# Performance work log

Measured on AMD Instinct MI355X. Metric: run time of the kernel, lower is better.

Reference implementation:

```python
"""Hybrid streaming-encoder trunk: DEPTH layers of parallel head-group token mixing plus a squared-ReLU MLP.

Each layer (pre-RMSNorm, plain residual adds):
  h = x + W_out( GroupRMSNorm( concat[ A(n), B(n), C(n) ] ) ),   n = RMSNorm(x)
  y = h + W_down( relu(W_up RMSNorm(h))^2 )
where one combined input projection of n is split column-wise into
  A: chunked attention (8 heads x 64) over own chunk + 8 previous chunks of 64 frames,
     learned per-head bias indexed by clipped relative distance
  B: short gated convolution (256 ch): Bg * causal_depthwise_conv3(Cg * xh)
  C: gMLP spatial gating (256 ch, 4 groups): u * (tril(W_s) LN(v) + b) in blocks of 128 positions
A final RMSNorm is applied after the last layer.

Inputs:  x (BATCH, SEQ, D_MODEL) float32 plus per-layer parameters stacked on a leading DEPTH axis.
Output:  (BATCH, SEQ, D_MODEL).
"""
import jax, jax.numpy as jnp
from jax import lax
import numpy as np

D_MODEL = 1024
BATCH = 2
SEQ = 16384
DEPTH = 4

CHUNK = 64
LEFT_CHUNKS = 8
BAND = (LEFT_CHUNKS + 1) * CHUNK
ATT_HEAD_DIM = 64
ATT_HEADS = D_MODEL // 128
ATT_WIDTH = ATT_HEADS * ATT_HEAD_DIM
REL_CLIP = 128
CONV_CH = D_MODEL // 4
CONV_K = 3
SG_WIDTH = D_MODEL // 4
SG_GROUPS = 4
SG_GROUP_DIM = SG_WIDTH // SG_GROUPS
SG_BLOCK = 128
GROUP_DIM = 64
MIX_WIDTH = ATT_WIDTH + CONV_CH + SG_WIDTH
N_GROUPS = MIX_WIDTH // GROUP_DIM
IN_WIDTH = 3 * ATT_WIDTH + 3 * CONV_CH + 2 * SG_WIDTH
D_FF = 4 * D_MODEL
EPS = 1e-6


def rms_norm(x, g):
    xf = x.astype(jnp.float32)
    y = xf * lax.rsqrt(jnp.mean(xf * xf, axis=-1, keepdims=True) + EPS)
    return (y * g.astype(jnp.float32)).astype(x.dtype)


def layer_norm(x, g, b):
    xf = x.astype(jnp.float32)
    mu = jnp.mean(xf, axis=-1, keepdims=True)
    var = jnp.mean(jnp.square(xf - mu), axis=-1, keepdims=True)
    y = (xf - mu) * lax.rsqrt(var + EPS)
    return (y * g.astype(jnp.float32) + b.astype(jnp.float32)).astype(x.dtype)


def chunked_rel_attention(q, k, v, rel_bias):
    b, s, h, dh = q.shape
    n_c = s // CHUNK
    qc = q.reshape(b, n_c, CHUNK, h, dh)
    pad = ((0, 0), (LEFT_CHUNKS, 0), (0, 0), (0, 0), (0, 0))
    kp = jnp.pad(k.reshape(b, n_c, CHUNK, h, dh), pad)
    vp = jnp.pad(v.reshape(b, n_c, CHUNK, h, dh), pad)
    kb = jnp.stack([kp[:, j:j + n_c] for j in range(LEFT_CHUNKS + 1)], axis=2).reshape(b, n_c, BAND, h, dh)
    vb = jnp.stack([vp[:, j:j + n_c] for j in range(LEFT_CHUNKS + 1)], axis=2).reshape(b, n_c, BAND, h, dh)
    rel = jnp.arange(CHUNK)[:, None] + LEFT_CHUNKS * CHUNK - jnp.arange(BAND)[None, :]
    idx = jnp.clip(rel, -REL_CLIP, REL_CLIP) + REL_CLIP
    bias = rel_bias.astype(jnp.float32)[:, idx]
    key_chunk = jnp.arange(n_c)[:, None] - LEFT_CHUNKS + jnp.arange(BAND)[None, :] // CHUNK
    valid = key_chunk >= 0
    scores = jnp.einsum('bnqhd,bnkhd->bnhqk', qc, kb).astype(jnp.float32) * (dh ** -0.5)
    scores = scores + bias[None, None]
    scores = jnp.where(valid[None, :, None, None, :], scores, jnp.float32(-1e30))
    p = jax.nn.softmax(scores, axis=-1).astype(v.dtype)
    out = jnp.einsum('bnhqk,bnkhd->bnqhd', p, vb)
    return out.reshape(b, s, h * dh)


def gated_short_conv(bg, cg, xh, conv_w):
    z = cg * xh
    s = z.shape[1]
    zp = jnp.pad(z, ((0, 0), (CONV_K - 1, 0), (0, 0)))
    y = sum(zp[:, j:j + s] * conv_w[j] for j in range(CONV_K))
    return bg * y


def spatial_gating(u, v, ln_g, ln_b, sg_w, sg_b):
    b, s, _ = u.shape
    u = jax.nn.gelu(u, approximate=False)
    v = layer_norm(jax.nn.gelu(v, approximate=False), ln_g, ln_b)
    vb = v.reshape(b, s // SG_BLOCK, SG_BLOCK, SG_GROUPS, SG_GROUP_DIM)
    mask = jnp.tril(jnp.ones((SG_BLOCK, SG_BLOCK), dtype=sg_w.dtype))
    ws = sg_w * mask[None]
    mixed = jnp.einsum('gts,bnsgc->bntgc', ws, vb) + sg_b.T[None, None, :, :, None]
    return u * mixed.reshape(b, s, SG_WIDTH)


def setup_inputs(seed: int = 0) -> dict:
    key = jax.random.key(seed)
    ks = jax.random.split(key, 16)
    f32 = jnp.float32
    nrm = lambda k, shp, sc: jax.random.normal(k, shp, f32) * sc
    return {
        "x": nrm(ks[0], (BATCH, SEQ, D_MODEL), 1.0),
        "mix_norm_g": 1.0 + nrm(ks[1], (DEPTH, D_MODEL), 0.02),
        "w_in": nrm(ks[2], (DEPTH, D_MODEL, IN_WIDTH), D_MODEL ** -0.5),
        "rel_bias": nrm(ks[3], (DEPTH, ATT_HEADS, 2 * REL_CLIP + 1), 0.1),
        "conv_w": nrm(ks[4], (DEPTH, CONV_K, CONV_CH), CONV_K ** -0.5),
        "sg_ln_g": 1.0 + nrm(ks[5], (DEPTH, SG_WIDTH), 0.02),
        "sg_ln_b": nrm(ks[6], (DEPTH, SG_WIDTH), 0.02),
        "sg_w": nrm(ks[7], (DEPTH, SG_GROUPS, SG_BLOCK, SG_BLOCK), 0.5 * SG_BLOCK ** -0.5),
        "sg_b": 1.0 + nrm(ks[8], (DEPTH, SG_GROUPS, SG_BLOCK), 0.02),
        "group_norm_g": 1.0 + nrm(ks[9], (DEPTH, MIX_WIDTH), 0.02),
        "w_out": nrm(ks[10], (DEPTH, MIX_WIDTH, D_MODEL), 0.5 * MIX_WIDTH ** -0.5),
        "mlp_norm_g": 1.0 + nrm(ks[11], (DEPTH, D_MODEL), 0.02),
        "w_up": nrm(ks[12], (DEPTH, D_MODEL, D_FF), D_MODEL ** -0.5),
        "w_down": nrm(ks[13], (DEPTH, D_FF, D_MODEL), 0.5 * D_FF ** -0.5),
        "final_norm_g": 1.0 + nrm(ks[14], (D_MODEL,), 0.02),
    }


def reference(x, mix_norm_g, w_in, rel_bias, conv_w, sg_ln_g, sg_ln_b, sg_w, sg_b,
              group_norm_g, w_out, mlp_norm_g, w_up, w_down, final_norm_g):
    b, s, _ = x.shape
    cuts = np.cumsum([ATT_WIDTH, ATT_WIDTH, ATT_WIDTH, CONV_CH, CONV_CH, CONV_CH, SG_WIDTH])
    for l in range(DEPTH):
        n = rms_norm(x, mix_norm_g[l])
        proj = jnp.einsum('bsd,de->bse', n, w_in[l])
        q, k, v, bg, cg, xh, su, sv = jnp.split(proj, cuts, axis=-1)
        shp = (b, s, ATT_HEADS, ATT_HEAD_DIM)
        y_a = chunked_rel_attention(q.reshape(shp), k.reshape(shp), v.reshape(shp), rel_bias[l])
        y_b = gated_short_conv(bg, cg, xh, conv_w[l])
        y_c = spatial_gating(su, sv, sg_ln_g[l], sg_ln_b[l], sg_w[l], sg_b[l])
        mixed = jnp.concatenate([y_a, y_b, y_c], axis=-1)
        g = group_norm_g[l].reshape(N_GROUPS, GROUP_DIM)
        mixed = rms_norm(mixed.reshape(b, s, N_GROUPS, GROUP_DIM), g).reshape(b, s, MIX_WIDTH)
        x = x + jnp.einsum('bse,ed->bsd', mixed, w_out[l])
        hdn = jnp.einsum('bsd,df->bsf', rms_norm(x, mlp_norm_g[l]), w_up[l])
        hdn = jnp.square(jax.nn.relu(hdn))
        x = x + jnp.einsum('bsf,fd->bsd', hdn, w_down[l])
    return rms_norm(x, final_norm_g)
```

## Files before the change

kernel.hip:

```cpp
#include <hip/hip_runtime.h>
#include <hip/hip_cooperative_groups.h>
#include <cstdio>
#include <cstdint>
namespace cg = cooperative_groups;
namespace pg8 {
#define PG8_LAS __attribute__((address_space(3)))
typedef unsigned short bf16_t;
typedef short bf16x8 __attribute__((ext_vector_type(8)));
typedef float f32x4 __attribute__((ext_vector_type(4)));
typedef unsigned u32x4 __attribute__((ext_vector_type(4)));
constexpr int BM = 256, BK = 64, HALF = 128, HTB = HALF * BK * 2  , STAGE_BYTES = 8 * HTB, NXCD = 8, WGM = 8;

__host__ __device__ __forceinline__ int lds_byte(int r, int c) { const int st = (r >> 4) * 2 + (c >> 5), rr = r & 15, cc = c & 31, ob = rr * 64 + cc * 2; return st * 1024 + (ob ^ (((ob >> 9) & 1) << 5)); }
__host__ __device__ __forceinline__ void stage_rc(int b, int& R, int& C) { const int st = b / 1024, sb = b % 1024, swz = sb ^ (((sb >> 9) & 1) << 5); R = (st >> 1) * 16 + swz / 64; C = (st & 1) * 32 + (swz % 64) / 2; }
__host__ __device__ __forceinline__ int perm32(int rho) { const int n = rho >> 4, i = rho & 15; return 8 * (i >> 2) + 4 * n + (i & 3); }

struct Unit { int pm, pn; };
struct Gemm { const bf16_t* A; const bf16_t* Bt; int M, N, K; };

struct StaticOrder {
    int nM, nN, nwg, G, c;
    __host__ __device__ void init(int M, int N, int G_, int c_) { nM = M / BM; nN = N / BM; nwg = nM * nN; G = G_; c = c_; }
    __host__ __device__ bool next(int i, Unit& u) const {
        const long L = (long)i * G + c; if (L >= nwg) return false;
        int wgid = (int)L; { const int q = nwg / NXCD, r = nwg % NXCD, xcd = wgid % NXCD, off = wgid / NXCD; wgid = (xcd < r ? xcd * (q + 1) : r * (q + 1) + (xcd - r) * q) + off; }
        const int nig = WGM * nN, gid = wgid / nig, fm = gid * WGM, gsz = (nM - fm) < WGM ? (nM - fm) : WGM;
        u.pm = fm + ((wgid % nig) % gsz); u.pn = (wgid % nig) / gsz; return true;
    }
    __device__ __forceinline__ void a_ready(const Unit&) const {}
    __device__ __forceinline__ void done(const Unit&) const {}
};

__device__ __forceinline__ unsigned cvt_pk_bf16(float lo, float hi) { unsigned r; asm volatile("v_cvt_pk_bf16_f32 %0, %1, %2" : "=v"(r) : "v"(lo), "v"(hi)); return r; }
typedef float f32x2 __attribute__((ext_vector_type(2)));
__device__ __forceinline__ f32x2 gelu_pk(f32x2 v) {
    const f32x2 av = __builtin_elementwise_abs(v), d = av * 0.2316418882f + 1.0f;
    f32x2 t; t.x = __builtin_amdgcn_rcpf(d.x); t.y = __builtin_amdgcn_rcpf(d.y);
    f32x2 q = t * 0.5307027145f + (-0.7265760135f); q = q * t + 0.7107068705f; q = q * t + (-0.142248368f); q = q * t + 0.127414796f; q = q * t;
    const f32x2 s = (v * v) * (-0.72134752044f);
    f32x2 e; e.x = __builtin_amdgcn_exp2f(s.x); e.y = __builtin_amdgcn_exp2f(s.y);
    const f32x2 m = v * (q * e), r = v - m;
    f32x2 o; o.x = v.x < 0.f ? m.x : r.x; o.y = v.y < 0.f ? m.y : r.y; return o;
}


typedef unsigned u32x2 __attribute__((ext_vector_type(2)));
typedef __bf16 bf16x2_t __attribute__((ext_vector_type(2)));
__device__ __forceinline__ unsigned cvtpk(float lo, float hi) { f32x2 v = {lo, hi}; bf16x2_t b = __builtin_convertvector(v, bf16x2_t); return __builtin_bit_cast(unsigned, b); }
constexpr float RMS_EPS = 1e-6f;
__device__ __forceinline__ float row_rstd(const char* rec) {
    const f32x4* p = (const f32x4*)rec;
    const f32x4 a = p[0], b = p[1], c = p[2], d = p[3];
    const f32x4 s = (a + b) + (c + d);
    const float t = (s[0] + s[1]) + (s[2] + s[3]);
    return __builtin_amdgcn_rsqf(t * (1.0f / 1024.0f) + RMS_EPS);
}
template <int MODE, int LDC> struct EpiAct {
    static constexpr bool PERM = true, AFTER_DRAIN = false;
    bf16_t* O; const float* ss; float qscale;
    __device__ __forceinline__ void operator()(const f32x4 (&acc)[2][2][4][2], const Unit& u, int wr, int wc, int fr, int fq) const {
        const int rl = wr * 64 + fr;
        unsigned ooff = (unsigned)(rl * LDC + wc * 32 + 8 * fq) * 2u, soff = (unsigned)rl * 64u;
        asm volatile("" : "+v"(ooff), "+v"(soff));
        char* obase = (char*)O + ((size_t)u.pm * BM * LDC + (size_t)u.pn * BM) * 2;
        const char* sbase = (const char*)ss + (size_t)u.pm * BM * 64;
        const float sc = (MODE == 0 && u.pn < 2) ? qscale : 1.0f; const bool act = (MODE == 0 && u.pn >= 9);
#pragma unroll
        for (int ai = 0; ai < 2; ++ai)
#pragma unroll
            for (int m = 0; m < 4; ++m) { const int ro = ai * HALF + m * 16; const float rs = row_rstd(sbase + soff + ro * 64) * sc; char* rowp = obase + ooff + (size_t)ro * LDC * 2;
#pragma unroll
                for (int bj = 0; bj < 2; ++bj) { f32x4 v0 = acc[ai][bj][m][0] * rs, v1 = acc[ai][bj][m][1] * rs;
                    if (MODE == 0) { if (act) { f32x2 a = gelu_pk((f32x2){v0[0], v0[1]}), b = gelu_pk((f32x2){v0[2], v0[3]}), c = gelu_pk((f32x2){v1[0], v1[1]}), d = gelu_pk((f32x2){v1[2], v1[3]});
                        v0 = (f32x4){a.x, a.y, b.x, b.y}; v1 = (f32x4){c.x, c.y, d.x, d.y}; } }
                    else { v0 = __builtin_elementwise_max(v0, (f32x4){0.f, 0.f, 0.f, 0.f}); v1 = __builtin_elementwise_max(v1, (f32x4){0.f, 0.f, 0.f, 0.f}); v0 = v0 * v0; v1 = v1 * v1; }
                    u32x4 w; w.x = cvtpk(v0[0], v0[1]); w.y = cvtpk(v0[2], v0[3]); w.z = cvtpk(v1[0], v1[1]); w.w = cvtpk(v1[2], v1[3]);
                    *(u32x4*)(rowp + bj * HALF * 2) = w; } }
    }
};
struct EpiRes {
    static constexpr bool PERM = false, AFTER_DRAIN = false;
    const float* base; float* out; bf16_t* xb; float* ss;
    __device__ __forceinline__ void operator()(const f32x4 (&acc)[2][2][4][2], const Unit& u, int wr, int wc, int fr, int fq) const {
        const int rl = wr * 64 + fr;
        unsigned eoff = (unsigned)(rl * 1024 + wc * 32 + 4 * fq), soff = (unsigned)(rl * 16 + wc) * 4u;
        asm volatile("" : "+v"(eoff), "+v"(soff));
        const size_t tile = (size_t)u.pm * BM * 1024 + (size_t)u.pn * BM;
        const char* bbase = (const char*)(base + tile); char* obase = (char*)(out + tile); char* xbase = (char*)(xb + tile);
        char* sbase = (char*)ss + (size_t)u.pm * BM * 64 + u.pn * 16;
#pragma unroll
        for (int ai = 0; ai < 2; ++ai)
#pragma unroll
            for (int m = 0; m < 4; ++m) { const int ro = ai * HALF + m * 16; float q = 0.f;
#pragma unroll
                for (int bj = 0; bj < 2; ++bj)
#pragma unroll
                    for (int n = 0; n < 2; ++n) { const unsigned e = eoff + ro * 1024 + bj * HALF + n * 16;
                        const f32x4 b = *(const f32x4*)(bbase + (size_t)e * 4); const f32x4 o = b + acc[ai][bj][m][n];
                        *(f32x4*)(obase + (size_t)e * 4) = o; u32x2 w; w.x = cvtpk(o[0], o[1]); w.y = cvtpk(o[2], o[3]); *(u32x2*)(xbase + (size_t)e * 2) = w;
                        q += (o[0] * o[0] + o[1] * o[1]) + (o[2] * o[2] + o[3] * o[3]); }
                q += __shfl_xor(q, 16); q += __shfl_xor(q, 32);
                if (fq == 0) *(float*)(sbase + soff + ro * 64) = q; }
    }
};
template <class Epi, class Sched, bool ALIGN_EPI = false, bool SP2 = false>
__device__ __forceinline__ void gemm_phase(PG8_LAS unsigned char* lds, const Gemm g, const Sched& S, const Epi& E) {
    int tid_ = threadIdx.x; asm volatile("" : "+v"(tid_));
    const int tid = tid_, wid = __builtin_amdgcn_readfirstlane(tid >> 6), lane = tid & 63, wr = wid >> 2, wc = wid & 3, fr = lane & 15, fq = lane >> 4;
    const int K = g.K, nt = K / BK;
    unsigned voffA[2], voffB[2];
#pragma unroll
    for (int i = 0; i < 2; ++i) { int R, C; stage_rc(tid * 16 + i * 8192, R, C); const int Rb = Epi::PERM ? ((R & ~31) + perm32(R & 31)) : R;
        voffA[i] = (unsigned)(R * K + C) * 2u; voffB[i] = (unsigned)(Rb * K + C) * 2u; }
    const size_t kstep = (size_t)(BK * 2);
    const size_t hstep = (size_t)HALF * K * 2;
    const size_t tstep = 2 * hstep;
    const unsigned ldsw = (unsigned)wid * 1024u;
    const int aoff = lds_byte(wr * 64 + fr, fq * 8), boff = lds_byte(wc * 32 + fr, fq * 8);
#define PG8_SA(b, h) (((b) * 2 + (h)) * HTB)
#define PG8_SB(b, h) ((4 + (b) * 2 + (h)) * HTB)
#define PG8_STAGE(bufoff, gbase, voff) do { _Pragma("unroll") for (int _i = 0; _i < 2; ++_i) \
        __builtin_amdgcn_global_load_lds((const unsigned*)((const char*)(gbase) + (voff)[_i]), (PG8_LAS unsigned*)(lds + (bufoff) + ldsw + _i * 8192), 16, 0, 0); } while (0)
#define PG8_LDA(dst, b, h) do { _Pragma("unroll") for (int m = 0; m < 4; ++m) _Pragma("unroll") for (int k = 0; k < 2; ++k) dst[m][k] = *(const PG8_LAS bf16x8*)(lds + PG8_SA(b, h) + aoff + m * 2048 + k * 1024); } while (0)
#define PG8_LDB(dst, b, h) do { _Pragma("unroll") for (int n = 0; n < 2; ++n) _Pragma("unroll") for (int k = 0; k < 2; ++k) dst[n][k] = *(const PG8_LAS bf16x8*)(lds + PG8_SB(b, h) + boff + n * 2048 + k * 1024); } while (0)
#define PG8_MMA(ai, bj, At, Bt) do { __builtin_amdgcn_s_setprio(1); _Pragma("unroll") for (int m = 0; m < 4; ++m) _Pragma("unroll") for (int n = 0; n < 2; ++n) _Pragma("unroll") for (int k = 0; k < 2; ++k) \
        acc[ai][bj][m][n] = __builtin_amdgcn_mfma_f32_16x16x32_bf16(Bt[n][k], At[m][k], acc[ai][bj][m][n], 0, 0, 0); __builtin_amdgcn_s_setprio(0); } while (0)
#define PG8_WAIT_V(n) asm volatile("s_waitcnt vmcnt(" #n ")" ::: "memory")
#define PG8_WAIT_L(n) asm volatile("s_waitcnt lgkmcnt(" #n ")" ::: "memory")
#define PG8_BAR __builtin_amdgcn_s_barrier()
#define PG8_SCHED __builtin_amdgcn_sched_barrier(0)
    Unit cur, nxt; int ui = 0;
    if (!S.next(0, cur)) return;
    f32x4 acc[2][2][4][2];
#pragma unroll
    for (int a = 0; a < 2; ++a)
#pragma unroll
        for (int b = 0; b < 2; ++b)
#pragma unroll
            for (int m = 0; m < 4; ++m)
#pragma unroll
                for (int n = 0; n < 2; ++n) acc[a][b][m][n] = (f32x4){0.f, 0.f, 0.f, 0.f};
    bf16x8 At[4][2], B0[2][2], B1[2][2];
    const char* cA = (const char*)g.A + (size_t)cur.pm * tstep; const char* cB = (const char*)g.Bt + (size_t)cur.pn * tstep;
    S.a_ready(cur);
    if constexpr (SP2) {
        PG8_STAGE(PG8_SB(0, 0), cB, voffB); PG8_STAGE(PG8_SB(0, 1), cB + hstep, voffB); PG8_STAGE(PG8_SA(0, 0), cA, voffA); PG8_STAGE(PG8_SA(0, 1), cA + hstep, voffA);
        if (wr == 1) PG8_BAR;
        PG8_WAIT_V(2); PG8_BAR;
        PG8_STAGE(PG8_SB(1, 0), cB + kstep, voffB); PG8_STAGE(PG8_SA(1, 0), cA + kstep, voffA); PG8_STAGE(PG8_SB(1, 1), cB + hstep + kstep, voffB);
        PG8_WAIT_V(6); PG8_BAR;
    } else {
        PG8_STAGE(PG8_SB(0, 0), cB, voffB); PG8_STAGE(PG8_SA(0, 0), cA, voffA); PG8_STAGE(PG8_SB(0, 1), cB + hstep, voffB); PG8_STAGE(PG8_SA(0, 1), cA + hstep, voffA);
        if (wr == 1) PG8_BAR;
        PG8_WAIT_V(4); PG8_BAR;
        PG8_STAGE(PG8_SB(1, 0), cB + kstep, voffB); PG8_STAGE(PG8_SA(1, 0), cA + kstep, voffA); PG8_STAGE(PG8_SB(1, 1), cB + hstep + kstep, voffB);
        PG8_WAIT_V(6); PG8_BAR;
    }
    for (;;) {
        const bool has_next = S.next(ui + 1, nxt);
        const char* nA = has_next ? (const char*)g.A + (size_t)nxt.pm * tstep : cA; const char* nB = has_next ? (const char*)g.Bt + (size_t)nxt.pn * tstep : cB;
        for (int t = 0; t < nt; t += 2) {
            const bool last = (t == nt - 2);
            const char* a1 = cA + (size_t)(t + 1) * kstep;
            const char* a2 = last ? nA : cA + (size_t)(t + 2) * kstep; const char* b2 = last ? nB : cB + (size_t)(t + 2) * kstep;
            const char* a3 = a2 + kstep; const char* b3 = b2 + kstep;
            if (last && has_next) S.a_ready(nxt);
            if constexpr (SP2) {
            PG8_LDB(B0, 0, 0); PG8_LDB(B1, 0, 1); PG8_SCHED; PG8_LDA(At, 0, 0); PG8_STAGE(PG8_SA(1, 1), a1 + hstep, voffA);
            PG8_WAIT_V(8); PG8_WAIT_L(0); PG8_BAR; PG8_MMA(0, 0, At, B0); PG8_MMA(0, 1, At, B1); PG8_BAR; PG8_SCHED;
            PG8_LDA(At, 0, 1); PG8_STAGE(PG8_SB(0, 0), b2, voffB); PG8_STAGE(PG8_SB(0, 1), b2 + hstep, voffB); PG8_STAGE(PG8_SA(0, 0), a2, voffA);
            PG8_WAIT_V(8); PG8_WAIT_L(0); PG8_BAR; PG8_MMA(1, 0, At, B0); PG8_MMA(1, 1, At, B1); PG8_BAR; PG8_SCHED;
            PG8_LDB(B0, 1, 0); PG8_LDB(B1, 1, 1); PG8_SCHED; PG8_LDA(At, 1, 0); PG8_STAGE(PG8_SA(0, 1), a2 + hstep, voffA);
            PG8_WAIT_V(8); PG8_WAIT_L(0); PG8_BAR; PG8_MMA(0, 0, At, B0); PG8_MMA(0, 1, At, B1); PG8_BAR; PG8_SCHED;
            PG8_LDA(At, 1, 1); PG8_STAGE(PG8_SB(1, 0), b3, voffB); PG8_STAGE(PG8_SB(1, 1), b3 + hstep, voffB); PG8_STAGE(PG8_SA(1, 0), a3, voffA);
            PG8_WAIT_V(8); PG8_WAIT_L(0); PG8_BAR; PG8_MMA(1, 0, At, B0); PG8_MMA(1, 1, At, B1); PG8_BAR; PG8_SCHED;
            } else {
            PG8_LDB(B0, 0, 0); PG8_SCHED; PG8_LDA(At, 0, 0); PG8_STAGE(PG8_SA(1, 1), a1 + hstep, voffA);
            PG8_WAIT_L(8); PG8_BAR; PG8_WAIT_L(0); PG8_MMA(0, 0, At, B0); PG8_BAR; PG8_SCHED;
            PG8_LDB(B1, 0, 1); PG8_STAGE(PG8_SB(0, 0), b2, voffB);
            PG8_BAR; PG8_WAIT_L(0); PG8_MMA(0, 1, At, B1); PG8_BAR;
            PG8_LDA(At, 0, 1); PG8_STAGE(PG8_SA(0, 0), a2, voffA);
            PG8_BAR; PG8_WAIT_L(0); PG8_MMA(1, 0, At, B0); PG8_BAR; PG8_SCHED;
            PG8_STAGE(PG8_SB(0, 1), b2 + hstep, voffB);
            PG8_WAIT_V(6); PG8_BAR; PG8_MMA(1, 1, At, B1); PG8_BAR;
            PG8_LDB(B0, 1, 0); PG8_SCHED; PG8_LDA(At, 1, 0); PG8_STAGE(PG8_SA(0, 1), a2 + hstep, voffA);
            PG8_WAIT_L(8); PG8_BAR; PG8_WAIT_L(0); PG8_MMA(0, 0, At, B0); PG8_BAR; PG8_SCHED;
            PG8_LDB(B1, 1, 1); PG8_STAGE(PG8_SB(1, 0), b3, voffB);
            PG8_BAR; PG8_WAIT_L(0); PG8_MMA(0, 1, At, B1); PG8_BAR;
            PG8_LDA(At, 1, 1); PG8_STAGE(PG8_SA(1, 0), a3, voffA);
            PG8_BAR; PG8_WAIT_L(0); PG8_MMA(1, 0, At, B0); PG8_BAR; PG8_SCHED;
            PG8_STAGE(PG8_SB(1, 1), b3 + hstep, voffB);
            PG8_WAIT_V(6); PG8_BAR; PG8_MMA(1, 1, At, B1); PG8_BAR;
            }
        }
        if constexpr (ALIGN_EPI) { if (wr == 0) PG8_BAR; }
        if constexpr (!Epi::AFTER_DRAIN) { E(acc, cur, wr, wc, fr, fq); S.done(cur); }
        if (!has_next) break;
#pragma unroll
        for (int a = 0; a < 2; ++a)
#pragma unroll
            for (int b = 0; b < 2; ++b)
#pragma unroll
                for (int m = 0; m < 4; ++m)
#pragma unroll
                    for (int n = 0; n < 2; ++n) acc[a][b][m][n] = (f32x4){0.f, 0.f, 0.f, 0.f};
        cur = nxt; cA = nA; cB = nB; ++ui;
        if constexpr (ALIGN_EPI) { if (wr == 1) PG8_BAR; }
    }
    PG8_WAIT_V(0);
    if constexpr (!ALIGN_EPI) { if (wr == 0) PG8_BAR; }
    PG8_BAR;
    if constexpr (Epi::AFTER_DRAIN) { E.fused(acc, cur, wr, wc, fr, fq, lds, wid, lane); S.done(cur); }
#undef PG8_SA
#undef PG8_SB
#undef PG8_STAGE
#undef PG8_LDA
#undef PG8_LDB
#undef PG8_MMA
#undef PG8_WAIT_V
#undef PG8_WAIT_L
#undef PG8_BAR
#undef PG8_SCHED
}
}

constexpr int BATCH = 2, SEQ = 16384, DM = 1024, DEPTH = 4, M_TOK = BATCH * SEQ;
constexpr int PW = 2816;
constexpr int COL_K = 512, COL_V = 1024, COL_BG = 1536, COL_CG = 1792, COL_XH = 2048, COL_SU = 2304, COL_SV = 2560;
constexpr int DFF = 4096, NCHUNK = SEQ / 64;
constexpr float LOG2E = 1.4426950408889634f;
constexpr float QSCALE = 0.125f * LOG2E;
constexpr float EPS = 1e-6f;

#define LAS __attribute__((address_space(3)))
typedef unsigned short bf16;
typedef short bf16x8 __attribute__((ext_vector_type(8)));
typedef short s16x4 __attribute__((ext_vector_type(4)));
typedef float f32x4 __attribute__((ext_vector_type(4)));
typedef float f32x2 __attribute__((ext_vector_type(2)));
typedef unsigned u32x4 __attribute__((ext_vector_type(4)));
typedef unsigned u32x2 __attribute__((ext_vector_type(2)));
using pg8::cvtpk;

__device__ __forceinline__ float bf_lo(unsigned w) { return __uint_as_float(w << 16); }
__device__ __forceinline__ float bf_hi(unsigned w) { return __uint_as_float(w & 0xffff0000u); }
__device__ __forceinline__ s16x4 tr_read(const LAS unsigned char* p) { return __builtin_bit_cast(s16x4, __builtin_amdgcn_ds_read_tr16_b64_v4i16((LAS s16x4*)p)); }
__device__ __forceinline__ bf16x8 cat8(s16x4 lo, s16x4 hi) { return __builtin_shufflevector(lo, hi, 0, 1, 2, 3, 4, 5, 6, 7); }
#define MFMA16(a, b, c) __builtin_amdgcn_mfma_f32_16x16x32_bf16((a), (b), (c), 0, 0, 0)

constexpr int VP = 144;
constexpr int ATT_WAVE_LDS = 64 * VP + 1040;
__device__ __forceinline__ void att_load_k(bf16x8 (&k)[4][2], const bf16* kb, int fr, int fq) {
#pragma unroll
    for (int kt = 0; kt < 4; ++kt)
#pragma unroll
        for (int ks = 0; ks < 2; ++ks) k[kt][ks] = *(const bf16x8*)(kb + (size_t)(kt * 16 + fr) * PW + ks * 32 + fq * 8);
}
__device__ __forceinline__ void att_load_v(u32x4 (&v)[8], const bf16* vb, int lane) {
#pragma unroll
    for (int i = 0; i < 8; ++i) v[i] = *(const u32x4*)(vb + (size_t)(i * 8 + (lane >> 3)) * PW + (lane & 7) * 8);
}
__device__ __forceinline__ void att_store_v(LAS unsigned char* Vl, const u32x4 (&v)[8], int lane) {
#pragma unroll
    for (int i = 0; i < 8; ++i) *(LAS u32x4*)(Vl + (i * 8 + (lane >> 3)) * VP + (lane & 7) * 16) = v[i];
}
__device__ __forceinline__ void attn_item(const bf16* proj, bf16* mixed, const float* relb, int b, int c, int hg, LAS unsigned char* lds, int wid, int lane) {
    const int h = hg * 4 + (wid >> 1), qh = wid & 1, fr = lane & 15, fq = lane >> 4;
    LAS unsigned char* Vl = lds + wid * ATT_WAVE_LDS;
    LAS float* tb = (LAS float*)(Vl + 64 * VP);
    const size_t tokq = (size_t)b * SEQ + (size_t)c * 64 + qh * 32;
    bf16x8 qf[2][2];
#pragma unroll
    for (int qt = 0; qt < 2; ++qt)
#pragma unroll
        for (int ks = 0; ks < 2; ++ks) qf[qt][ks] = *(const bf16x8*)(proj + (tokq + qt * 16 + fr) * PW + h * 64 + ks * 32 + fq * 8);
    for (int i = lane; i < 257; i += 64) tb[i] = relb[h * 257 + i] * LOG2E;
    float mrun[2] = {-1e30f, -1e30f}, lrun[2] = {0.f, 0.f};
    f32x4 o[4][2];
#pragma unroll
    for (int dt = 0; dt < 4; ++dt)
#pragma unroll
        for (int qt = 0; qt < 2; ++qt) o[dt][qt] = (f32x4){0.f, 0.f, 0.f, 0.f};
    const int j0 = (c < 8) ? 8 - c : 0;
    const bf16* kbase = proj + ((size_t)b * SEQ) * PW + COL_K + h * 64;
    bf16x8 kf[4][2]; u32x4 vn[8];
    { const bf16* kb = kbase + (size_t)(c - 8 + j0) * 64 * PW; att_load_k(kf, kb, fr, fq); att_load_v(vn, kb + (COL_V - COL_K), lane); }
    att_store_v(Vl, vn, lane);
    asm volatile("" ::: "memory");
    const int iq0 = qh * 32 + fr;
    for (int j = j0; j <= 8; ++j) {
        bf16x8 kn[4][2];
        { const int jn = (j < 8) ? j + 1 : 8; const bf16* kb = kbase + (size_t)(c - 8 + jn) * 64 * PW; att_load_k(kn, kb, fr, fq); att_load_v(vn, kb + (COL_V - COL_K), lane); }
        f32x4 s[4][2];
#pragma unroll
        for (int kt = 0; kt < 4; ++kt)
#pragma unroll
            for (int qt = 0; qt < 2; ++qt) { f32x4 a = (f32x4){0.f, 0.f, 0.f, 0.f}; a = MFMA16(kf[kt][0], qf[qt][0], a); a = MFMA16(kf[kt][1], qf[qt][1], a); s[kt][qt] = a; }
        if (j <= 5) { const float bc = tb[256];
#pragma unroll
            for (int kt = 0; kt < 4; ++kt)
#pragma unroll
                for (int qt = 0; qt < 2; ++qt) s[kt][qt] = s[kt][qt] + bc;
        } else { const int cb = 512 - 64 * j;
#pragma unroll
            for (int kt = 0; kt < 4; ++kt)
#pragma unroll
                for (int qt = 0; qt < 2; ++qt)
#pragma unroll
                    for (int r = 0; r < 4; ++r) { int rel = (iq0 + qt * 16) - (kt * 16 + 4 * fq + r) + cb; rel = rel < -128 ? -128 : (rel > 128 ? 128 : rel); s[kt][qt][r] += tb[rel + 128]; }
        }
        bf16x8 pf[2][2];
#pragma unroll
        for (int qt = 0; qt < 2; ++qt) {
            float mx = s[0][qt][0];
#pragma unroll
            for (int kt = 0; kt < 4; ++kt)
#pragma unroll
                for (int r = 0; r < 4; ++r) mx = fmaxf(mx, s[kt][qt][r]);
            mx = fmaxf(mx, __shfl_xor(mx, 16)); mx = fmaxf(mx, __shfl_xor(mx, 32));
            const float mn = fmaxf(mrun[qt], mx), al = __builtin_amdgcn_exp2f(mrun[qt] - mn); mrun[qt] = mn;
            float ps = 0.f;
#pragma unroll
            for (int kt = 0; kt < 4; ++kt)
#pragma unroll
                for (int r = 0; r < 4; ++r) { const float p = __builtin_amdgcn_exp2f(s[kt][qt][r] - mn); s[kt][qt][r] = p; ps += p; }
            lrun[qt] = lrun[qt] * al + ps;
#pragma unroll
            for (int dt = 0; dt < 4; ++dt) o[dt][qt] = o[dt][qt] * al;
#pragma unroll
            for (int s2 = 0; s2 < 2; ++s2) { u32x4 w; w.x = cvtpk(s[2 * s2][qt][0], s[2 * s2][qt][1]); w.y = cvtpk(s[2 * s2][qt][2], s[2 * s2][qt][3]);
                w.z = cvtpk(s[2 * s2 + 1][qt][0], s[2 * s2 + 1][qt][1]); w.w = cvtpk(s[2 * s2 + 1][qt][2], s[2 * s2 + 1][qt][3]); pf[qt][s2] = __builtin_bit_cast(bf16x8, w); }
        }
        const LAS unsigned char* vrd = Vl + (4 * fq + (fr >> 2)) * VP + (lane & 3) * 8;
#pragma unroll
        for (int s2 = 0; s2 < 2; ++s2)
#pragma unroll
            for (int dt = 0; dt < 4; ++dt) {
                const s16x4 lo = tr_read(vrd + (32 * s2) * VP + dt * 32), hi = tr_read(vrd + (32 * s2 + 16) * VP + dt * 32);
                const bf16x8 vf = cat8(lo, hi);
#pragma unroll
                for (int qt = 0; qt < 2; ++qt) o[dt][qt] = MFMA16(vf, pf[qt][s2], o[dt][qt]);
            }
        asm volatile("" ::: "memory");
        att_store_v(Vl, vn, lane);
        asm volatile("" ::: "memory");
#pragma unroll
        for (int kt = 0; kt < 4; ++kt)
#pragma unroll
            for (int ks = 0; ks < 2; ++ks) kf[kt][ks] = kn[kt][ks];
    }
#pragma unroll
    for (int qt = 0; qt < 2; ++qt) {
        float l = lrun[qt]; l += __shfl_xor(l, 16); l += __shfl_xor(l, 32);
        const float inv = 1.0f / l; float q = 0.f;
#pragma unroll
        for (int dt = 0; dt < 4; ++dt) { o[dt][qt] = o[dt][qt] * inv; const f32x4 v = o[dt][qt]; q += (v[0] * v[0] + v[1] * v[1]) + (v[2] * v[2] + v[3] * v[3]); }
        q += __shfl_xor(q, 16); q += __shfl_xor(q, 32);
        const float rs = __builtin_amdgcn_rsqf(q * (1.0f / 64.0f) + EPS);
        bf16* op = mixed + (tokq + qt * 16 + fr) * DM + h * 64 + 4 * fq;
#pragma unroll
        for (int dt = 0; dt < 4; ++dt) { const f32x4 v = o[dt][qt] * rs; u32x2 w; w.x = cvtpk(v[0], v[1]); w.y = cvtpk(v[2], v[3]); *(u32x2*)(op + dt * 16) = w; }
    }
}

__device__ __forceinline__ void unpack8(float (&f)[8], u32x4 w) { f[0] = bf_lo(w.x); f[1] = bf_hi(w.x); f[2] = bf_lo(w.y); f[3] = bf_hi(w.y); f[4] = bf_lo(w.z); f[5] = bf_hi(w.z); f[6] = bf_lo(w.w); f[7] = bf_hi(w.w); }
__device__ __forceinline__ void conv_item(const bf16* proj, bf16* mixed, const float* cw, int item, int tid) {
    const int oc = tid & 31, c0 = oc * 8;
    float w0[8], w1[8], w2[8];
#pragma unroll
    for (int i = 0; i < 8; ++i) { w0[i] = cw[c0 + i]; w1[i] = cw[256 + c0 + i]; w2[i] = cw[512 + c0 + i]; }
#pragma unroll 1
    for (int pass = 0; pass < 4; ++pass) {
        const int t = item * 64 + pass * 16 + (tid >> 5), ts = t & (SEQ - 1);
        const bf16* rp = proj + (size_t)t * PW + c0;
        float bg[8], z[8], y[8], a[8], x[8];
        unpack8(bg, *(const u32x4*)(rp + COL_BG));
        unpack8(a, *(const u32x4*)(rp + COL_CG)); unpack8(x, *(const u32x4*)(rp + COL_XH));
#pragma unroll
        for (int i = 0; i < 8; ++i) y[i] = w2[i] * (a[i] * x[i]);
        if (ts >= 1) { unpack8(a, *(const u32x4*)(rp - PW + COL_CG)); unpack8(x, *(const u32x4*)(rp - PW + COL_XH));
#pragma unroll
            for (int i = 0; i < 8; ++i) y[i] += w1[i] * (a[i] * x[i]); }
        if (ts >= 2) { unpack8(a, *(const u32x4*)(rp - 2 * PW + COL_CG)); unpack8(x, *(const u32x4*)(rp - 2 * PW + COL_XH));
#pragma unroll
            for (int i = 0; i < 8; ++i) y[i] += w0[i] * (a[i] * x[i]); }
        float q = 0.f;
#pragma unroll
        for (int i = 0; i < 8; ++i) { z[i] = bg[i] * y[i]; q += z[i] * z[i]; }
        q += __shfl_xor(q, 1); q += __shfl_xor(q, 2); q += __shfl_xor(q, 4);
        const float rs = __builtin_amdgcn_rsqf(q * (1.0f / 64.0f) + EPS);
        u32x4 w; w.x = cvtpk(z[0] * rs, z[1] * rs); w.y = cvtpk(z[2] * rs, z[3] * rs); w.z = cvtpk(z[4] * rs, z[5] * rs); w.w = cvtpk(z[6] * rs, z[7] * rs);
        *(u32x4*)(mixed + (size_t)t * DM + 512 + c0) = w;
    }
}

constexpr int GP = 544;
__device__ __forceinline__ void gate_item(const bf16* proj, bf16* mixed, const float* lng, const float* lnb, const bf16* wsb, const float* sgb, int blk, LAS unsigned char* lds, int tid, int wid, int lane) {
    const size_t tok0 = (size_t)blk * 128;
    { const int tk = tid >> 2, part = tid & 3;
        const bf16* rp = proj + (tok0 + tk) * PW + COL_SV + part * 64;
        float x[64];
#pragma unroll
        for (int i = 0; i < 8; ++i) { float f[8]; unpack8(f, *(const u32x4*)(rp + i * 8));
#pragma unroll
            for (int k = 0; k < 8; ++k) x[i * 8 + k] = f[k]; }
        float sm = 0.f;
#pragma unroll
        for (int i = 0; i < 64; ++i) sm += x[i];
        sm += __shfl_xor(sm, 1); sm += __shfl_xor(sm, 2);
        const float mu = sm * (1.0f / 256.0f); float q = 0.f;
#pragma unroll
        for (int i = 0; i < 64; ++i) { x[i] -= mu; q += x[i] * x[i]; }
        q += __shfl_xor(q, 1); q += __shfl_xor(q, 2);
        const float rs = __builtin_amdgcn_rsqf(q * (1.0f / 256.0f) + EPS);
        LAS unsigned char* wp = lds + tk * GP + part * 128;
#pragma unroll
        for (int i = 0; i < 8; ++i) { const f32x4 g0 = *(const f32x4*)(lng + part * 64 + i * 8), g1 = *(const f32x4*)(lng + part * 64 + i * 8 + 4), b0 = *(const f32x4*)(lnb + part * 64 + i * 8), b1 = *(const f32x4*)(lnb + part * 64 + i * 8 + 4);
            u32x4 w; w.x = cvtpk(x[i * 8 + 0] * rs * g0[0] + b0[0], x[i * 8 + 1] * rs * g0[1] + b0[1]); w.y = cvtpk(x[i * 8 + 2] * rs * g0[2] + b0[2], x[i * 8 + 3] * rs * g0[3] + b0[3]);
            w.z = cvtpk(x[i * 8 + 4] * rs * g1[0] + b1[0], x[i * 8 + 5] * rs * g1[1] + b1[1]); w.w = cvtpk(x[i * 8 + 6] * rs * g1[2] + b1[2], x[i * 8 + 7] * rs * g1[3] + b1[3]);
            *(LAS u32x4*)(wp + i * 16) = w; }
    }
    __syncthreads();
    {
        const int g = wid >> 1, th = wid & 1, fr = lane & 15, fq = lane >> 4;
        f32x4 acc[4][4];
#pragma unroll
        for (int ct = 0; ct < 4; ++ct)
#pragma unroll
            for (int tt = 0; tt < 4; ++tt) acc[ct][tt] = (f32x4){0.f, 0.f, 0.f, 0.f};
        const int nks = th ? 4 : 2;
        const LAS unsigned char* vrd = lds + (8 * fq + (fr >> 2)) * GP + g * 128 + (lane & 3) * 8;
        const bf16* wrow = wsb + ((size_t)g * 128 + th * 64 + fr) * 128 + 8 * fq;
#pragma unroll 1
        for (int ks = 0; ks < nks; ++ks) {
            bf16x8 vf[4];
#pragma unroll
            for (int ct = 0; ct < 4; ++ct) { const s16x4 lo = tr_read(vrd + (32 * ks) * GP + ct * 32), hi = tr_read(vrd + (32 * ks + 4) * GP + ct * 32); vf[ct] = cat8(lo, hi); }
#pragma unroll
            for (int tt = 0; tt < 4; ++tt) { const bf16x8 wf = *(const bf16x8*)(wrow + (size_t)(tt * 16) * 128 + ks * 32);
#pragma unroll
                for (int ct = 0; ct < 4; ++ct) acc[ct][tt] = MFMA16(vf[ct], wf, acc[ct][tt]); }
        }
#pragma unroll
        for (int tt = 0; tt < 4; ++tt) { const int t = th * 64 + tt * 16 + fr; const float bias = sgb[g * 128 + t];
            const bf16* up = proj + (tok0 + t) * PW + COL_SU + g * 64 + 4 * fq; float q = 0.f; f32x4 v[4];
#pragma unroll
            for (int ct = 0; ct < 4; ++ct) { const u32x2 uw = *(const u32x2*)(up + ct * 16); const f32x4 uu = (f32x4){bf_lo(uw.x), bf_hi(uw.x), bf_lo(uw.y), bf_hi(uw.y)};
                v[ct] = uu * (acc[ct][tt] + bias); q += (v[ct][0] * v[ct][0] + v[ct][1] * v[ct][1]) + (v[ct][2] * v[ct][2] + v[ct][3] * v[ct][3]); }
            q += __shfl_xor(q, 16); q += __shfl_xor(q, 32);
            const float rs = __builtin_amdgcn_rsqf(q * (1.0f / 64.0f) + EPS);
            bf16* op = mixed + (tok0 + t) * DM + 768 + g * 64 + 4 * fq;
#pragma unroll
            for (int ct = 0; ct < 4; ++ct) { const f32x4 r = v[ct] * rs; u32x2 w; w.x = cvtpk(r[0], r[1]); w.y = cvtpk(r[2], r[3]); *(u32x2*)(op + ct * 16) = w; }
        }
    }
    __syncthreads();
}

constexpr size_t MiB = 1u << 20;
constexpr size_t SZ_WIN = (size_t)PW * DM * 2, SZ_WOUT = (size_t)DM * DM * 2, SZ_WUP = (size_t)DFF * DM * 2, SZ_WDN = (size_t)DM * DFF * 2, SZ_WSG = (size_t)4 * 128 * 128 * 2;
constexpr size_t WS_WIN = 0;
constexpr size_t WS_WOUT = WS_WIN + DEPTH * SZ_WIN;
constexpr size_t WS_WUP = WS_WOUT + DEPTH * SZ_WOUT;
constexpr size_t WS_WDN = WS_WUP + DEPTH * SZ_WUP;
constexpr size_t WS_WSG = WS_WDN + DEPTH * SZ_WDN;
constexpr size_t WS_SS = WS_WSG + DEPTH * SZ_WSG;
constexpr size_t WS_XB = WS_SS + (size_t)M_TOK * 16 * 4;
constexpr size_t WS_PROJ = WS_XB + (size_t)M_TOK * DM * 2;
constexpr size_t WS_MIX = WS_PROJ + (size_t)M_TOK * PW * 2;
constexpr size_t WS_HDN = WS_PROJ;
constexpr size_t WS_END = WS_HDN + (size_t)M_TOK * DFF * 2;
static_assert(WS_MIX + (size_t)M_TOK * DM * 2 <= WS_END, "hdn covers proj + mixed");
static_assert(WS_WOUT % 256 == 0 && WS_WUP % 256 == 0 && WS_WDN % 256 == 0 && WS_WSG % 256 == 0 && WS_SS % 256 == 0 && WS_XB % 256 == 0 && WS_PROJ % 256 == 0 && WS_MIX % 256 == 0, "alignment");

constexpr int NWAVES = 8;
constexpr int LDS_BYTES = 132096;
static_assert(8 * ATT_WAVE_LDS <= 131072 && 128 * GP <= 131072, "LDS map");

__device__ __forceinline__ unsigned f2bf(float f) { unsigned u = __builtin_bit_cast(unsigned, f); return (u + 0x7fffu + ((u >> 16) & 1u)) >> 16; }
__device__ __forceinline__ unsigned pk2(float lo, float hi) { return f2bf(lo) | (f2bf(hi) << 16); }
__device__ __forceinline__ float wave_sum(float v) {
#pragma unroll
    for (int o = 1; o < 64; o <<= 1) v += __shfl_xor(v, o);
    return v;
}
__device__ __forceinline__ void p0_transpose_item(const float* W, const float* gain, int K, int N, bf16* WT, LAS float* scr, int item, int lane) {
    const int nblk = N / 32, kb = item / nblk, nb = item % nblk, k0 = 64 * kb, n0 = 32 * nb;
#pragma unroll 8
    for (int i = 0; i < 32; ++i) { const int kk = 2 * i + (lane >> 5); const float gsc = gain ? gain[k0 + kk] : 1.0f; scr[kk * 33 + (lane & 31)] = W[(size_t)(k0 + kk) * N + n0 + (lane & 31)] * gsc; }
    asm volatile("s_waitcnt lgkmcnt(0)" ::: "memory");
    const int c = lane & 7;
#pragma unroll
    for (int j = 0; j < 4; ++j) { const int n = (lane >> 3) + 8 * j; const LAS float* s = scr + (8 * c) * 33 + n;
        u32x4 o; o.x = pk2(s[0 * 33], s[1 * 33]); o.y = pk2(s[2 * 33], s[3 * 33]); o.z = pk2(s[4 * 33], s[5 * 33]); o.w = pk2(s[6 * 33], s[7 * 33]);
        *(u32x4*)(WT + (size_t)(n0 + n) * K + k0 + 8 * c) = o; }
    asm volatile("s_waitcnt lgkmcnt(0)" ::: "memory");
}

struct Args { const float* in[15]; float* out; unsigned char* ws; };

__global__ void __launch_bounds__(NWAVES * 64, 2) trunk_fwd(Args args) {
    extern __shared__ __attribute__((aligned(16))) unsigned char lds_raw[];
    cg::grid_group grid = cg::this_grid();
    LAS unsigned char* lds = (LAS unsigned char*)lds_raw;
    const int G = gridDim.x, bx = blockIdx.x;
    const int vcu = (G % 8 == 0) ? (bx % 8) * (G / 8) + bx / 8 : bx;
    unsigned char* ws = args.ws;
    const float* x_in = args.in[0];
    float* X = args.out;
    bf16* XB = (bf16*)(ws + WS_XB); float* SS = (float*)(ws + WS_SS);
    bf16* PROJ = (bf16*)(ws + WS_PROJ); bf16* MIXB = (bf16*)(ws + WS_MIX); bf16* HDN = (bf16*)(ws + WS_HDN);

    {
        int tid = threadIdx.x; asm volatile("" : "+v"(tid)); const int lane = tid & 63, wid = __builtin_amdgcn_readfirstlane(tid >> 6);
        LAS float* scr = (LAS float*)(lds + wid * 16384);
        const int gw = vcu * NWAVES + wid, NGW = G * NWAVES;
        constexpr int I_IN = (DM / 64) * (PW / 32), I_OUT = (DM / 64) * (DM / 32), I_UP = (DM / 64) * (DFF / 32), I_DN = (DFF / 64) * (DM / 32), I_L = I_IN + I_OUT + I_UP + I_DN;
        for (int it = gw; it < DEPTH * I_L; it += NGW) {
            const int l = it / I_L; int r = it % I_L;
            if (r < I_IN) { p0_transpose_item(args.in[2] + (size_t)l * DM * PW, args.in[1] + l * DM, DM, PW, (bf16*)(ws + WS_WIN + l * SZ_WIN), scr, r, lane); continue; } r -= I_IN;
            if (r < I_OUT) { p0_transpose_item(args.in[10] + (size_t)l * DM * DM, args.in[9] + l * DM, DM, DM, (bf16*)(ws + WS_WOUT + l * SZ_WOUT), scr, r, lane); continue; } r -= I_OUT;
            if (r < I_UP) { p0_transpose_item(args.in[12] + (size_t)l * DM * DFF, args.in[11] + l * DM, DM, DFF, (bf16*)(ws + WS_WUP + l * SZ_WUP), scr, r, lane); continue; } r -= I_UP;
            p0_transpose_item(args.in[13] + (size_t)l * DFF * DM, nullptr, DFF, DM, (bf16*)(ws + WS_WDN + l * SZ_WDN), scr, r, lane);
        }
        { const float* sw = args.in[7]; bf16* wsg = (bf16*)(ws + WS_WSG);
            for (int i = bx * 512 + tid; i < DEPTH * 4 * 128 * 128 / 2; i += G * 512) { const int e = 2 * i, t = (e >> 7) & 127, s = e & 127; const f32x2 v = *(const f32x2*)(sw + e);
                ((unsigned*)wsg)[i] = pk2(s <= t ? v.x : 0.f, (s + 1) <= t ? v.y : 0.f); } }
        for (int m = gw; m < M_TOK; m += NGW) {
            const f32x4* xr = (const f32x4*)(x_in + (size_t)m * DM) + lane; unsigned long long* o8 = (unsigned long long*)(XB + (size_t)m * DM) + lane; float q = 0.f;
#pragma unroll
            for (int j = 0; j < 4; ++j) { const f32x4 v = xr[64 * j]; q += (v.x * v.x + v.y * v.y) + (v.z * v.z + v.w * v.w); o8[64 * j] = (unsigned long long)pk2(v.x, v.y) | ((unsigned long long)pk2(v.z, v.w) << 32); }
            q = wave_sum(q);
            if (lane < 16) SS[(size_t)m * 16 + lane] = (lane == 0) ? q : 0.f;
        }
    }
    grid.sync();

#pragma unroll 1
    for (int l = 0; l < DEPTH; ++l) {
        {
            pg8::Gemm g{XB, (const bf16*)(ws + WS_WIN + l * SZ_WIN), M_TOK, PW, DM}; pg8::StaticOrder S; S.init(M_TOK, PW, G, bx);
            pg8::EpiAct<0, PW> E{PROJ, SS, QSCALE};
            pg8::gemm_phase<pg8::EpiAct<0, PW>, pg8::StaticOrder, true, true>(lds, g, S, E);
        }
        grid.sync();
        {
            int tid = threadIdx.x; asm volatile("" : "+v"(tid));
            const int lane = tid & 63, wid = __builtin_amdgcn_readfirstlane(tid >> 6);
            const float* relb = args.in[3] + (size_t)l * 8 * 257;
            for (int u = vcu; u < BATCH * 2 * NCHUNK; u += G) { const int c = u % NCHUNK, bh = u / NCHUNK; attn_item(PROJ, MIXB, relb, bh >> 1, c, bh & 1, lds, wid, lane); }
            for (int u = bx; u < M_TOK / 64; u += G) conv_item(PROJ, MIXB, args.in[4] + (size_t)l * 3 * 256, u, tid);
            __syncthreads();
            for (int u = bx; u < M_TOK / 128; u += G)
                gate_item(PROJ, MIXB, args.in[5] + l * 256, args.in[6] + l * 256, (const bf16*)(ws + WS_WSG + l * SZ_WSG), args.in[8] + l * 512, u, lds, tid, wid, lane);
        }
        grid.sync();
        {
            pg8::Gemm g{MIXB, (const bf16*)(ws + WS_WOUT + l * SZ_WOUT), M_TOK, DM, DM}; pg8::StaticOrder S; S.init(M_TOK, DM, G, bx);
            pg8::EpiRes E{l == 0 ? x_in : (const float*)X, X, XB, SS};
            pg8::gemm_phase<pg8::EpiRes, pg8::StaticOrder, true, true>(lds, g, S, E);
        }
        grid.sync();
        {
            pg8::Gemm g{XB, (const bf16*)(ws + WS_WUP + l * SZ_WUP), M_TOK, DFF, DM}; pg8::StaticOrder S; S.init(M_TOK, DFF, G, bx);
            pg8::EpiAct<1, DFF> E{HDN, SS, 1.0f};
            pg8::gemm_phase<pg8::EpiAct<1, DFF>, pg8::StaticOrder, true, true>(lds, g, S, E);
        }
        grid.sync();
        {
            pg8::Gemm g{HDN, (const bf16*)(ws + WS_WDN + l * SZ_WDN), M_TOK, DM, DFF}; pg8::StaticOrder S; S.init(M_TOK, DM, G, bx);
            pg8::EpiRes E{X, X, XB, SS};
            pg8::gemm_phase<pg8::EpiRes, pg8::StaticOrder, true, true>(lds, g, S, E);
        }
        grid.sync();
    }
    {
        int tidf = threadIdx.x; asm volatile("" : "+v"(tidf)); const int lane = tidf & 63, wid = __builtin_amdgcn_readfirstlane(tidf >> 6);
        const int gw = vcu * NWAVES + wid, NGW = G * NWAVES; const f32x4* gp = (const f32x4*)args.in[14] + lane;
        for (int m = gw; m < M_TOK; m += NGW) {
            f32x4* xr = (f32x4*)(X + (size_t)m * DM) + lane; f32x4 v[4]; float q = 0.f;
#pragma unroll
            for (int j = 0; j < 4; ++j) { v[j] = xr[64 * j]; q += (v[j].x * v[j].x + v[j].y * v[j].y) + (v[j].z * v[j].z + v[j].w * v[j].w); }
            const float rs = 1.0f / sqrtf(wave_sum(q) * (1.0f / DM) + EPS);
#pragma unroll
            for (int j = 0; j < 4; ++j) xr[64 * j] = v[j] * rs * gp[64 * j];
        }
    }
}

extern "C" void kernel_launch(void* const* d_in, const int* in_sizes, int n_in, void* d_out, int out_size, void* d_ws, size_t ws_size, hipStream_t stream) {
    static int grid = 0;
    if (grid == 0) {
        if (n_in != 15 || in_sizes[0] != M_TOK * DM || out_size != M_TOK * DM || ws_size < WS_END) { fprintf(stderr, "kernel_launch: unexpected shapes (n_in %d, in0 %d, out %d, ws %zu < %zu); nothing launched\n", n_in, n_in > 0 ? in_sizes[0] : -1, out_size, ws_size, (size_t)WS_END); grid = -1; return; }
        int dev = 0, cus = 0, per_cu = 0;
        if (hipGetDevice(&dev) != hipSuccess || hipDeviceGetAttribute(&cus, hipDeviceAttributeMultiprocessorCount, dev) != hipSuccess) { grid = -1; return; }
        if (hipFuncSetAttribute((const void*)trunk_fwd, hipFuncAttributeMaxDynamicSharedMemorySize, LDS_BYTES) != hipSuccess) { fprintf(stderr, "kernel_launch: hipFuncSetAttribute failed\n"); grid = -1; return; }
        if (hipOccupancyMaxActiveBlocksPerMultiprocessor(&per_cu, (const void*)trunk_fwd, NWAVES * 64, LDS_BYTES) != hipSuccess || per_cu < 1) { fprintf(stderr, "kernel_launch: occupancy query says %d blocks per CU\n", per_cu); per_cu = 1; }
        (void)hipGetLastError();
        grid = cus * per_cu;
    }
    if (grid < 0) return;
    Args a{};
    for (int i = 0; i < 15; ++i) a.in[i] = (const float*)d_in[i];
    a.out = (float*)d_out; a.ws = (unsigned char*)d_ws;
    void* kargs[] = {&a};
    hipError_t e = hipLaunchCooperativeKernel((const void*)trunk_fwd, dim3(grid), dim3(NWAVES * 64), kargs, LDS_BYTES, stream);
    if (e != hipSuccess) fprintf(stderr, "kernel_launch: cooperative launch failed: %s (grid %d)\n", hipGetErrorString(e), grid);
}
```

Measured before the change: 4.993 ms.

## Replace grid.sync with hierarchical per-XCD atomic barrier

Swaps the cooperative-groups grid.sync calls between phases for a custom two-level barrier. Workgroups first arrive on a per-XCD counter, and one leader per XCD then arrives on a top-level counter. The aim is to cut cross-die atomic traffic and barrier latency across the 20 syncs per call. It adds a control region in the workspace that is zeroed by a memset each launch, spin loops with a timeout escape, and a REP_P2 debug repeat macro that defaults to 1.

```diff
diff --git a/kernel.hip b/kernel.hip
--- a/kernel.hip
+++ b/kernel.hip
@@ -469,13 +469,82 @@
 constexpr size_t WS_PROJ = WS_XB + (size_t)M_TOK * DM * 2;
 constexpr size_t WS_MIX = WS_PROJ + (size_t)M_TOK * PW * 2;
 constexpr size_t WS_HDN = WS_PROJ;
-constexpr size_t WS_END = WS_HDN + (size_t)M_TOK * DFF * 2;
-static_assert(WS_MIX + (size_t)M_TOK * DM * 2 <= WS_END, "hdn covers proj + mixed");
+constexpr size_t WS_CTL = WS_HDN + (size_t)M_TOK * DFF * 2, CTL_BYTES = 65536;
+constexpr size_t WS_END = WS_CTL + CTL_BYTES;
+static_assert(WS_MIX + (size_t)M_TOK * DM * 2 <= WS_CTL, "hdn covers proj + mixed");
 static_assert(WS_WOUT % 256 == 0 && WS_WUP % 256 == 0 && WS_WDN % 256 == 0 && WS_WSG % 256 == 0 && WS_SS % 256 == 0 && WS_XB % 256 == 0 && WS_PROJ % 256 == 0 && WS_MIX % 256 == 0, "alignment");
 
 constexpr int NWAVES = 8;
 constexpr int LDS_BYTES = 132096;
 static_assert(8 * ATT_WAVE_LDS <= 131072 && 128 * GP <= 131072, "LDS map");
+
+#define XB_TMO      128
+#define XB_XCNT(j)  (256  + 64 * (j))
+#define XB_XSUB(j)  (1280 + 64 * (j))
+#define XB_XGEN(j)  (2304 + 64 * (j))
+#define XB_TOP      3328
+#define XB_TOPGEN   3392
+#define XCD_BAR_WORDS 3456
+#define XB_SPIN_CAP (1u << 18)
+
+__device__ __forceinline__ unsigned xb_ld(unsigned* p)              { return __hip_atomic_load(p, __ATOMIC_RELAXED, __HIP_MEMORY_SCOPE_AGENT); }
+__device__ __forceinline__ unsigned xb_add(unsigned* p, unsigned v) { return __hip_atomic_fetch_add(p, v, __ATOMIC_RELAXED, __HIP_MEMORY_SCOPE_AGENT); }
+__device__ __forceinline__ unsigned xb_xcc_id() { return (unsigned)__builtin_amdgcn_s_getreg((3 << 11) | 20) & 0xFu; }
+#define XB_SPIN(cond, bar) do { unsigned _sp = 0; while (cond) { __builtin_amdgcn_s_sleep(1); \
+    if ((++_sp & 255u) == 0u) { if (xb_ld(&(bar)[XB_TMO])) break; if (_sp > XB_SPIN_CAP) { atomicAdd(&(bar)[XB_TMO], 1u); break; } } } } while (0)
+
+struct XcdBarrier {
+    unsigned* bar; unsigned x;
+    volatile LAS unsigned* st;
+};
+
+__device__ __forceinline__ XcdBarrier xcd_barrier_post(unsigned* bar, volatile LAS unsigned* st) {
+    XcdBarrier b; b.bar = bar; b.x = xb_xcc_id(); b.st = st;
+    if (threadIdx.x == 0) (void)xb_add(&bar[XB_XCNT(b.x)], 1u);
+    return b;
+}
+__device__ __forceinline__ void xcd_barrier_complete(unsigned* bar, unsigned x, unsigned& nloc, unsigned& nx) {
+    const unsigned G = gridDim.x * gridDim.y * gridDim.z;
+    unsigned sum, cnt, mine, sp = 0u;
+    for (;;) {
+        sum = 0u; cnt = 0u; mine = 0u;
+#pragma unroll
+        for (unsigned j = 0; j < 16; ++j) { const unsigned c = xb_ld(&bar[XB_XCNT(j)]); sum += c; cnt += (c > 0u) ? 1u : 0u; mine = (j == x) ? c : mine; }
+        if (sum == G) break;
+        __builtin_amdgcn_s_sleep(1);
+        if ((++sp & 255u) == 0u) { if (xb_ld(&bar[XB_TMO])) break; if (sp > XB_SPIN_CAP) { atomicAdd(&bar[XB_TMO], 1u); break; } }
+    }
+    nloc = mine > 0u ? mine : 1u; nx = cnt > 0u ? cnt : 1u;
+}
+
+__device__ __forceinline__ void xcd_barrier(const XcdBarrier& b) {
+    asm volatile("s_waitcnt vmcnt(0)" ::: "memory");
+    __syncthreads();
+    if (threadIdx.x == 0) {
+        unsigned* bar = b.bar;
+        __builtin_amdgcn_s_waitcnt(0);
+        unsigned nloc = b.st[0], nx = b.st[1];
+        if (nloc == 0u) { xcd_barrier_complete(bar, b.x, nloc, nx); b.st[0] = nloc; b.st[1] = nx; }
+        const unsigned old = xb_add(&bar[XB_XSUB(b.x)], 1u);
+        const unsigned gen = old / nloc;
+        if (old + 1u == (gen + 1u) * nloc) {
+            __builtin_amdgcn_fence(__ATOMIC_RELEASE, "agent");
+            asm volatile("s_waitcnt vmcnt(0)" ::: "memory");
+            const unsigned og = xb_add(&bar[XB_TOP], 1u);
+            const unsigned tg = og / nx;
+            if (og + 1u == (tg + 1u) * nx) xb_add(&bar[XB_TOPGEN], 1u);
+            else XB_SPIN(xb_ld(&bar[XB_TOPGEN]) == tg, bar);
+            __builtin_amdgcn_fence(__ATOMIC_ACQUIRE, "agent");
+            xb_add(&bar[XB_XGEN(b.x)], 1u);
+            asm volatile("s_waitcnt vmcnt(0)" ::: "memory");
+        } else {
+            XB_SPIN(xb_ld(&bar[XB_XGEN(b.x)]) == gen, bar);
+            __builtin_amdgcn_fence(__ATOMIC_ACQUIRE, "agent");
+            asm volatile("s_waitcnt vmcnt(0)" ::: "memory");
+        }
+    }
+    __syncthreads();
+}
 
 __device__ __forceinline__ unsigned f2bf(float f) { unsigned u = __builtin_bit_cast(unsigned, f); return (u + 0x7fffu + ((u >> 16) & 1u)) >> 16; }
 __device__ __forceinline__ unsigned pk2(float lo, float hi) { return f2bf(lo) | (f2bf(hi) << 16); }
@@ -506,6 +575,9 @@
     const int G = gridDim.x, bx = blockIdx.x;
     const int vcu = (G % 8 == 0) ? (bx % 8) * (G / 8) + bx / 8 : bx;
     unsigned char* ws = args.ws;
+    if (threadIdx.x < 64) ((LAS unsigned*)(lds + 131072))[threadIdx.x] = 0u;
+    __syncthreads();
+    const XcdBarrier bar = xcd_barrier_post((unsigned*)(ws + WS_CTL), (volatile LAS unsigned*)(lds + 131072));
     const float* x_in = args.in[0];
     float* X = args.out;
     bf16* XB = (bf16*)(ws + WS_XB); float* SS = (float*)(ws + WS_SS);
@@ -543,8 +615,12 @@
             pg8::EpiAct<0, PW> E{PROJ, SS, QSCALE};
             pg8::gemm_phase<pg8::EpiAct<0, PW>, pg8::StaticOrder, true, true>(lds, g, S, E);
         }
-        grid.sync();
-        {
+        xcd_barrier(bar);
+#ifndef REP_P2
+#define REP_P2 1
+#endif
+#pragma unroll 1
+        for (int rep = 0; rep < REP_P2; ++rep) {
             int tid = threadIdx.x; asm volatile("" : "+v"(tid));
             const int lane = tid & 63, wid = __builtin_amdgcn_readfirstlane(tid >> 6);
             const float* relb = args.in[3] + (size_t)l * 8 * 257;
@@ -554,25 +630,25 @@
             for (int u = bx; u < M_TOK / 128; u += G)
                 gate_item(PROJ, MIXB, args.in[5] + l * 256, args.in[6] + l * 256, (const bf16*)(ws + WS_WSG + l * SZ_WSG), args.in[8] + l * 512, u, lds, tid, wid, lane);
         }
-        grid.sync();
+        xcd_barrier(bar);
         {
             pg8::Gemm g{MIXB, (const bf16*)(ws + WS_WOUT + l * SZ_WOUT), M_TOK, DM, DM}; pg8::StaticOrder S; S.init(M_TOK, DM, G, bx);
             pg8::EpiRes E{l == 0 ? x_in : (const float*)X, X, XB, SS};
             pg8::gemm_phase<pg8::EpiRes, pg8::StaticOrder, true, true>(lds, g, S, E);
         }
-        grid.sync();
+        xcd_barrier(bar);
         {
             pg8::Gemm g{XB, (const bf16*)(ws + WS_WUP + l * SZ_WUP), M_TOK, DFF, DM}; pg8::StaticOrder S; S.init(M_TOK, DFF, G, bx);
             pg8::EpiAct<1, DFF> E{HDN, SS, 1.0f};
             pg8::gemm_phase<pg8::EpiAct<1, DFF>, pg8::StaticOrder, true, true>(lds, g, S, E);
         }
-        grid.sync();
+        xcd_barrier(bar);
         {
             pg8::Gemm g{HDN, (const bf16*)(ws + WS_WDN + l * SZ_WDN), M_TOK, DM, DFF}; pg8::StaticOrder S; S.init(M_TOK, DM, G, bx);
             pg8::EpiRes E{X, X, XB, SS};
             pg8::gemm_phase<pg8::EpiRes, pg8::StaticOrder, true, true>(lds, g, S, E);
         }
-        grid.sync();
+        xcd_barrier(bar);
     }
     {
         int tidf = threadIdx.x; asm volatile("" : "+v"(tidf)); const int lane = tidf & 63, wid = __builtin_amdgcn_readfirstlane(tidf >> 6);
@@ -600,6 +676,7 @@
         grid = cus * per_cu;
     }
     if (grid < 0) return;
+    if (hipMemsetAsync((char*)d_ws + WS_CTL, 0, CTL_BYTES, stream) != hipSuccess) { fprintf(stderr, "kernel_launch: memset failed\n"); return; }
     Args a{};
     for (int i = 0; i < 15; ++i) a.in[i] = (const float*)d_in[i];
     a.out = (float*)d_out; a.ws = (unsigned char*)d_ws;
```

Result: faster. 4.582 ms (-8.2%).
